# Optimization experiments

Hardware: AMD Instinct MI355X
Metric: run time of the kernel (lower is better)

The kernel has to match this reference:

```python
"""One inference step of a 2-layer hybrid decoder trunk (YOCO-style dual path).

Layer pattern (DEPTH layers, N_A = DEPTH // 2 pooling layers, then N_B = DEPTH - N_A MLA layers):
  A layer : h += pool_scale * GroupLinear(causal multi-scale mean pool(u) - u),  u = RMSNorm(h)
  B layer : h += MLA(RMSNorm(h)) attending to ONE shared compressed latent + rotary key,
            computed once from the stream after the last A layer (incl. its MLP and PLE add)
  every layer then: h += W2 relu(W1 RMSNorm(h))^2 ;  h += sigmoid(RMSNorm(h) Wg) * (p[i] Wp)
  final RMSNorm.

Inputs:
  x_prompt (BATCH, SEQ, D_MODEL), x_sample (DEC_BATCH, DEC_SEQ, D_MODEL)
  p_prompt (DEPTH, BATCH, SEQ, PLE_DIM), p_sample (DEPTH, DEC_BATCH, DEC_SEQ, PLE_DIM)
  state_pool (N_A, DEC_BATCH, POOL_BUF, D_MODEL): last POOL_BUF normalised pooling inputs
  cache_latent (N_POOL_PAGES, PAGE_SIZE, KV_RANK), cache_krope (N_POOL_PAGES, PAGE_SIZE, QK_ROPE): paged
  page_table (DEC_BATCH, PAST_LEN // PAGE_SIZE) int32, then the weights.

Returns the tuple
  (y_prompt (BATCH, SEQ, D_MODEL),
   y_sample (DEC_BATCH, DEC_SEQ, D_MODEL),
   pool_prompt (N_A, BATCH, POOL_BUF, D_MODEL),
   pool_sample (N_A, DEC_BATCH, POOL_BUF, D_MODEL),
   latent_prompt (BATCH, SEQ, KV_RANK), krope_prompt (BATCH, SEQ, QK_ROPE),
   latent_sample (DEC_BATCH, DEC_SEQ, KV_RANK), krope_sample (DEC_BATCH, DEC_SEQ, QK_ROPE))
"""
import math
import jax, jax.numpy as jnp
from jax import lax

D_MODEL = 1024
BATCH = 2
SEQ = 8192
DEPTH = 2
DEC_BATCH = 128
DEC_SEQ = 8
PAST_LEN = 8192
PAGE_SIZE = 128

N_A = DEPTH // 2
N_B = DEPTH - N_A
POOL_WINDOWS = (2, 4, 8, 16)
POOL_GROUPS = 4
POOL_GC = D_MODEL // POOL_GROUPS
POOL_BUF = max(POOL_WINDOWS) - 1
N_HEADS = D_MODEL // 128
Q_RANK = 3 * D_MODEL // 8
KV_RANK = D_MODEL // 4
QK_NOPE = 128
QK_ROPE = 64
V_DIM = 128
SM_SCALE = 1.0 / math.sqrt(QK_NOPE + QK_ROPE)
ROPE_THETA = 10000.0
D_FF = 4 * D_MODEL
PLE_DIM = 256
Q_BLOCK = 128
NORM_EPS = 1e-6
NEG_INF = -1e30


def _rmsnorm(x, g):
    xf = x.astype(jnp.float32)
    y = xf * lax.rsqrt(jnp.mean(xf * xf, axis=-1, keepdims=True) + NORM_EPS)
    return (y * g.astype(jnp.float32)).astype(x.dtype)


def _rope(x, pos):
    half = x.shape[-1] // 2
    inv_freq = jnp.power(ROPE_THETA, -jnp.arange(half, dtype=jnp.float32) / half)
    ang = pos.astype(jnp.float32)[:, None] * inv_freq[None, :]
    cos = jnp.cos(ang)[:, None, :]
    sin = jnp.sin(ang)[:, None, :]
    xf = x.astype(jnp.float32)
    x1, x2 = xf[..., :half], xf[..., half:]
    return jnp.concatenate([x1 * cos - x2 * sin, x2 * cos + x1 * sin], axis=-1).astype(x.dtype)


def _pool_mixer(u, buf, start_pos, w_grp, scale):
    T = u.shape[1]
    u_ext = jnp.concatenate([buf.astype(u.dtype), u], axis=1)
    cs = jnp.cumsum(u_ext.astype(jnp.float32), axis=1)
    cs = jnp.concatenate([jnp.zeros_like(cs[:, :1]), cs], axis=1)
    end = cs[:, POOL_BUF + 1:POOL_BUF + 1 + T]
    pos = start_pos + jnp.arange(T)
    uf = u.astype(jnp.float32)
    diffs = []
    for g, w in enumerate(POOL_WINDOWS):
        sl = slice(g * POOL_GC, (g + 1) * POOL_GC)
        win = end[..., sl] - cs[:, POOL_BUF + 1 - w:POOL_BUF + 1 - w + T, sl]
        cnt = jnp.minimum(pos + 1, w).astype(jnp.float32)[None, :, None]
        diffs.append(win / cnt - uf[..., sl])
    d = jnp.stack(diffs, axis=2).astype(u.dtype)
    mixed = jnp.einsum('btgc,gcd->btgd', d, w_grp).reshape(u.shape)
    return mixed * scale, u_ext[:, -POOL_BUF:]


def _shared_kv(h, pos, norm_kv, w_dkv, kv_norm):
    ckr = _rmsnorm(h, norm_kv) @ w_dkv
    c = _rmsnorm(ckr[..., :KV_RANK], kv_norm)
    kr = _rope(ckr[..., KV_RANK:][:, :, None, :], pos)[:, :, 0, :]
    return c, kr


def _mla_queries(u, pos, w_dq, q_norm, w_uq, w_uk):
    cq = _rmsnorm(u @ w_dq, q_norm)
    q = jnp.einsum('btr,rhe->bthe', cq, w_uq)
    q_lat = jnp.einsum('bthn,rhn->bthr', q[..., :QK_NOPE], w_uk)
    return q_lat, _rope(q[..., QK_NOPE:], pos)


def _latent_attend(q_lat, q_rope, parts):
    scores = []
    for c, kr, mask in parts:
        s = (jnp.einsum('bqhr,bkr->bhqk', q_lat, c)
             + jnp.einsum('bqhe,bke->bhqk', q_rope, kr)).astype(jnp.float32) * SM_SCALE
        if mask is not None:
            s = jnp.where(mask, s, NEG_INF)
        scores.append(s)
    probs = jax.nn.softmax(jnp.concatenate(scores, axis=-1), axis=-1)
    outs = []
    off = 0
    for c, _, _ in parts:
        n = c.shape[1]
        outs.append(jnp.einsum('bhqk,bkr->bqhr', probs[..., off:off + n].astype(c.dtype), c))
        off += n
    return sum(outs[1:], outs[0])


def _prompt_attention(q_lat, q_rope, c, kr):
    b, S = q_lat.shape[:2]
    nb = S // Q_BLOCK
    k_pos = jnp.arange(S)

    def blk(args):
        ql, qr, qpos = args
        mask = k_pos[None, :] <= qpos[:, None]
        return _latent_attend(ql, qr, [(c, kr, mask)])

    def split(a):
        return jnp.moveaxis(a.reshape((b, nb, Q_BLOCK) + a.shape[2:]), 1, 0)

    out = lax.map(blk, (split(q_lat), split(q_rope), k_pos.reshape(nb, Q_BLOCK)))
    return jnp.moveaxis(out, 0, 1).reshape((b, S) + out.shape[3:])


def _trunk(x, p, pool_state, past_c, past_kr, start_pos, w):
    T = x.shape[1]
    pos = start_pos + jnp.arange(T)
    h = x
    new_pool = []
    c = kr = None
    for i in range(DEPTH):
        u = _rmsnorm(h, w['norm_mix'][i])
        if i < N_A:
            mix, buf = _pool_mixer(u, pool_state[i], start_pos, w['pool_w'][i], w['pool_scale'][i])
            new_pool.append(buf)
        else:
            j = i - N_A
            q_lat, q_rope = _mla_queries(u, pos, w['w_dq'][j], w['q_norm'][j], w['w_uq'][j], w['w_uk'])
            if past_c is None:
                att = _prompt_attention(q_lat, q_rope, c, kr)
            else:
                causal = jnp.arange(T)[None, :] <= jnp.arange(T)[:, None]
                att = _latent_attend(q_lat, q_rope, [(past_c, past_kr, None), (c, kr, causal)])
            o = jnp.einsum('bqhr,rhv->bqhv', att, w['w_uv'])
            mix = jnp.einsum('bqhv,hvd->bqd', o, w['w_o'][j])
        h = h + mix
        a = jax.nn.relu(_rmsnorm(h, w['norm_mlp'][i]) @ w['w_up'][i])
        h = h + (a * a) @ w['w_down'][i]
        gate = jax.nn.sigmoid(_rmsnorm(h, w['norm_ple'][i]) @ w['w_ple_gate'][i])
        h = h + gate * (p[i] @ w['w_ple_proj'][i])
        if i == N_A - 1:
            c, kr = _shared_kv(h, pos, w['norm_kv'], w['w_dkv'], w['kv_norm'])
    return _rmsnorm(h, w['norm_final']), jnp.stack(new_pool), c, kr


def setup_inputs(seed: int = 0) -> dict:
    key = jax.random.key(seed)
    ks = iter(jax.random.split(key, 40))
    f32 = jnp.float32

    def nrm(shape, scale=1.0):
        return jax.random.normal(next(ks), shape, f32) * scale

    def gain(shape):
        return 1.0 + 0.1 * nrm(shape)

    n_pages = PAST_LEN // PAGE_SIZE
    n_pool = (DEC_BATCH * n_pages * 5) // 4
    page_table = jax.random.permutation(next(ks), n_pool)[:DEC_BATCH * n_pages]
    page_table = page_table.reshape(DEC_BATCH, n_pages).astype(jnp.int32)
    return {
        'x_prompt': nrm((BATCH, SEQ, D_MODEL)),
        'x_sample': nrm((DEC_BATCH, DEC_SEQ, D_MODEL)),
        'p_prompt': nrm((DEPTH, BATCH, SEQ, PLE_DIM)),
        'p_sample': nrm((DEPTH, DEC_BATCH, DEC_SEQ, PLE_DIM)),
        'state_pool': nrm((N_A, DEC_BATCH, POOL_BUF, D_MODEL)),
        'cache_latent': nrm((n_pool, PAGE_SIZE, KV_RANK)),
        'cache_krope': nrm((n_pool, PAGE_SIZE, QK_ROPE)),
        'page_table': page_table,
        'norm_mix': gain((DEPTH, D_MODEL)),
        'norm_mlp': gain((DEPTH, D_MODEL)),
        'norm_ple': gain((DEPTH, D_MODEL)),
        'pool_w': nrm((N_A, POOL_GROUPS, POOL_GC, POOL_GC), POOL_GC ** -0.5),
        'pool_scale': gain((N_A, D_MODEL)),
        'norm_kv': gain((D_MODEL,)),
        'w_dkv': nrm((D_MODEL, KV_RANK + QK_ROPE), D_MODEL ** -0.5),
        'kv_norm': gain((KV_RANK,)),
        'w_uk': nrm((KV_RANK, N_HEADS, QK_NOPE), KV_RANK ** -0.5),
        'w_uv': nrm((KV_RANK, N_HEADS, V_DIM), KV_RANK ** -0.5),
        'w_dq': nrm((N_B, D_MODEL, Q_RANK), D_MODEL ** -0.5),
        'q_norm': gain((N_B, Q_RANK)),
        'w_uq': nrm((N_B, Q_RANK, N_HEADS, QK_NOPE + QK_ROPE), Q_RANK ** -0.5),
        'w_o': nrm((N_B, N_HEADS, V_DIM, D_MODEL), (N_HEADS * V_DIM) ** -0.5),
        'w_up': nrm((DEPTH, D_MODEL, D_FF), D_MODEL ** -0.5),
        'w_down': nrm((DEPTH, D_FF, D_MODEL), D_FF ** -0.5),
        'w_ple_gate': nrm((DEPTH, D_MODEL, D_MODEL), D_MODEL ** -0.5),
        'w_ple_proj': nrm((DEPTH, PLE_DIM, D_MODEL), PLE_DIM ** -0.5),
        'norm_final': gain((D_MODEL,)),
    }


def reference(x_prompt, x_sample, p_prompt, p_sample, state_pool, cache_latent, cache_krope, page_table,
              norm_mix, norm_mlp, norm_ple, pool_w, pool_scale, norm_kv, w_dkv, kv_norm, w_uk, w_uv,
              w_dq, q_norm, w_uq, w_o, w_up, w_down, w_ple_gate, w_ple_proj, norm_final):
    w = dict(norm_mix=norm_mix, norm_mlp=norm_mlp, norm_ple=norm_ple, pool_w=pool_w,
             pool_scale=pool_scale, norm_kv=norm_kv, w_dkv=w_dkv, kv_norm=kv_norm, w_uk=w_uk,
             w_uv=w_uv, w_dq=w_dq, q_norm=q_norm, w_uq=w_uq, w_o=w_o, w_up=w_up, w_down=w_down,
             w_ple_gate=w_ple_gate, w_ple_proj=w_ple_proj, norm_final=norm_final)
    zero_pool = jnp.zeros((N_A, x_prompt.shape[0], POOL_BUF, D_MODEL), x_prompt.dtype)
    y_prompt, pool_prompt, latent_prompt, krope_prompt = _trunk(
        x_prompt, p_prompt, zero_pool, None, None, 0, w)
    b = page_table.shape[0]
    n_past = page_table.shape[1] * PAGE_SIZE
    past_c = cache_latent[page_table].reshape(b, n_past, KV_RANK)
    past_kr = cache_krope[page_table].reshape(b, n_past, QK_ROPE)
    y_sample, pool_sample, latent_sample, krope_sample = _trunk(
        x_sample, p_sample, state_pool, past_c, past_kr, PAST_LEN, w)
    return (y_prompt, y_sample, pool_prompt, pool_sample, latent_prompt, krope_prompt, latent_sample, krope_sample)
```

## Files before the change

kernel.hip:

```cpp
#include <hip/hip_runtime.h>
#include <cstdio>
#include <cstdint>

#ifndef MK_N_LAUNCHES
#define MK_N_LAUNCHES 1
#endif

#define GAS __attribute__((address_space(1)))
#define LAS __attribute__((address_space(3)))
typedef unsigned short bf16_t;
typedef short bf16x8 __attribute__((ext_vector_type(8)));
typedef float f32x4 __attribute__((ext_vector_type(4)));
typedef float f32x16 __attribute__((ext_vector_type(16)));
typedef unsigned u32x2 __attribute__((ext_vector_type(2)));
typedef unsigned u32x4 __attribute__((ext_vector_type(4)));

constexpr int D = 1024, FF = 4096, PLE = 256, SEQ = 8192, NBATCH = 2, DB = 128, DS = 8;
constexpr int MP = NBATCH * SEQ;
constexpr int MS = DB * DS;
constexpr int M = MP + MS;
constexpr int KVR = 256, ROPE = 64, QR = 384, NH = 8, NOPE = 128, VD = 128, QH = NOPE + ROPE;
constexpr int NDKVQ = 768;
constexpr int PAST = 8192, PAGE = 128, NPG = PAST / PAGE;
constexpr float EPS = 1e-6f;
constexpr float SM_SCALE = 0.07216878364870322f;
constexpr float LOG2E = 1.4426950408889634f;
constexpr float CEXP = SM_SCALE * LOG2E;
constexpr int NPOS = PAST + DS;

constexpr size_t O_Y = 0;
constexpr size_t O_PP = (size_t)M * D;
constexpr size_t O_PS = O_PP + (size_t)NBATCH * 15 * D;
constexpr size_t O_LP = O_PS + (size_t)DB * 15 * D;
constexpr size_t O_KP = O_LP + (size_t)MP * KVR;
constexpr size_t O_LS = O_KP + (size_t)MP * ROPE;
constexpr size_t O_KS = O_LS + (size_t)MS * KVR;
constexpr size_t O_END = O_KS + (size_t)MS * ROPE;

constexpr size_t al256(size_t x) { return (x + 255) / 256 * 256; }
constexpr size_t WS_CTL = 0, CTL_BYTES = 1u << 20;
constexpr size_t WS_WPOOL = CTL_BYTES;
constexpr size_t WS_WUP   = WS_WPOOL + al256((size_t)1024 * 256 * 2);
constexpr size_t WS_WDOWN = WS_WUP   + al256((size_t)2 * FF * D * 2);
constexpr size_t WS_WGATE = WS_WDOWN + al256((size_t)2 * FF * D * 2);
constexpr size_t WS_WPROJ = WS_WGATE + al256((size_t)2 * D * D * 2);
constexpr size_t WS_WDKVQ = WS_WPROJ + al256((size_t)2 * D * PLE * 2);
constexpr size_t WS_WUQ   = WS_WDKVQ + al256((size_t)NDKVQ * D * 2);
constexpr size_t WS_WUKT  = WS_WUQ   + al256((size_t)NH * QH * QR * 2);
constexpr size_t WS_WUVT  = WS_WUKT  + al256((size_t)1024 * 256 * 2);
constexpr size_t WS_WUVP  = WS_WUVT  + al256((size_t)1024 * 256 * 2);
constexpr size_t WS_WUKB  = WS_WUVP  + al256((size_t)1024 * 256 * 2);
constexpr size_t WS_WO    = WS_WUKB  + al256((size_t)1024 * 256 * 2);
constexpr size_t WS_CS    = WS_WO    + al256((size_t)D * D * 2);
constexpr size_t WS_RSTD0 = WS_CS    + al256((size_t)NPOS * 64 * 4);
constexpr size_t WS_DBUF  = WS_RSTD0 + al256((size_t)M * 4);
constexpr size_t WS_PB    = WS_DBUF  + al256((size_t)M * D * 2);
constexpr size_t WS_HBA   = WS_PB    + al256((size_t)2 * M * PLE * 2);
constexpr size_t WS_HBB   = WS_HBA   + al256((size_t)M * D * 2);
constexpr size_t WS_SSQ   = WS_HBB   + al256((size_t)M * D * 2);
constexpr size_t WS_ABUF  = WS_SSQ   + al256((size_t)6 * M * 16 * 4);
constexpr size_t WS_PROJ  = WS_ABUF  + al256((size_t)M * FF * 2);
constexpr size_t WS_RAW   = WS_PROJ  + al256((size_t)2 * M * D * 2);
constexpr size_t WS_CB    = WS_RAW   + al256((size_t)M * NDKVQ * 4);
constexpr size_t WS_KRBS  = WS_CB    + al256((size_t)M * KVR * 2);
constexpr size_t WS_CQB   = WS_KRBS  + al256((size_t)MS * ROPE * 2);
constexpr size_t WS_RSTDQ = WS_CQB   + al256((size_t)M * QR * 2);
constexpr size_t WS_QBUF  = WS_RSTDQ + al256((size_t)M * 4);
constexpr size_t WS_QS    = WS_QBUF  + al256((size_t)M * NH * QH * 2);
constexpr size_t WS_KFULL = WS_QS    + al256((size_t)MS * NH * 320 * 2);
constexpr size_t WS_VT    = WS_KFULL + al256((size_t)16 * SEQ * QH * 2);
constexpr size_t WS_OBUF  = WS_VT    + al256((size_t)16 * VD * SEQ * 2);
constexpr size_t WS_PART  = WS_OBUF  + al256((size_t)M * D * 2);
constexpr size_t WS_ML    = WS_PART  + al256((size_t)DB * 8 * 64 * 256 * 4);
constexpr size_t WS_END   = WS_ML    + al256((size_t)DB * 8 * 64 * 2 * 4);

constexpr int CW_BAR = 4096;

constexpr int RING_BYTES = 131072;
constexpr int LDS_BYTES = 147456;
constexpr int MISC_OFF = LDS_BYTES - 256;

typedef float f32x2 __attribute__((ext_vector_type(2)));
typedef __bf16 nbf16x2 __attribute__((ext_vector_type(2)));
__device__ __forceinline__ unsigned pk2(float lo, float hi) { const f32x2 v = {lo, hi}; return __builtin_bit_cast(unsigned, __builtin_convertvector(v, nbf16x2)); }
__device__ __forceinline__ unsigned f2bf(float f) { return pk2(f, 0.f) & 0xffffu; }
__device__ __forceinline__ float bf2f(unsigned short b) { return __builtin_bit_cast(float, ((unsigned)b) << 16); }
__device__ __forceinline__ f32x4 unpk4(u32x2 w) { f32x4 r; r.x = __builtin_bit_cast(float, w.x << 16); r.y = __builtin_bit_cast(float, w.x & 0xffff0000u); r.z = __builtin_bit_cast(float, w.y << 16); r.w = __builtin_bit_cast(float, w.y & 0xffff0000u); return r; }
__device__ __forceinline__ bf16x8 pack8(const float* v) { u32x4 w; w.x = pk2(v[0], v[1]); w.y = pk2(v[2], v[3]); w.z = pk2(v[4], v[5]); w.w = pk2(v[6], v[7]); return __builtin_bit_cast(bf16x8, w); }
__device__ __forceinline__ bf16x8 pack8v(f32x4 a, f32x4 b) { u32x4 w; w.x = pk2(a.x, a.y); w.y = pk2(a.z, a.w); w.z = pk2(b.x, b.y); w.w = pk2(b.z, b.w); return __builtin_bit_cast(bf16x8, w); }
__device__ __forceinline__ float wave_sum(float v) {
#pragma unroll
    for (int o = 1; o < 64; o <<= 1) v += __shfl_xor(v, o);
    return v;
}
__device__ __forceinline__ int crow(int r, int hi) { return (r & 3) + 8 * (r >> 2) + 4 * hi; }
#define LDS_WAIT() asm volatile("s_waitcnt lgkmcnt(0)" ::: "memory")
#define VM_WAIT() asm volatile("s_waitcnt vmcnt(0)" ::: "memory")

#define XB_TMO      128
#define XB_XCNT(j)  (256  + 64 * (j))
#define XB_XSUB(j)  (1280 + 64 * (j))
#define XB_XGEN(j)  (2304 + 64 * (j))
#define XB_TOP      3328
#define XB_TOPGEN   3392
#define XCD_BAR_WORDS 3456
#define XB_SPIN_CAP (1u << 18)
__device__ __forceinline__ unsigned xb_ld(unsigned* p)              { return __hip_atomic_load(p, __ATOMIC_RELAXED, __HIP_MEMORY_SCOPE_AGENT); }
__device__ __forceinline__ unsigned xb_add(unsigned* p, unsigned v) { return __hip_atomic_fetch_add(p, v, __ATOMIC_RELAXED, __HIP_MEMORY_SCOPE_AGENT); }
__device__ __forceinline__ unsigned xb_xcc_id() { return (unsigned)__builtin_amdgcn_s_getreg((3 << 11) | 20) & 0xFu; }
#define XB_SPIN(cond, bar) do { unsigned _sp = 0; while (cond) { __builtin_amdgcn_s_sleep(1); \
    if ((++_sp & 255u) == 0u) { if (xb_ld(&(bar)[XB_TMO])) break; if (_sp > XB_SPIN_CAP) { atomicAdd(&(bar)[XB_TMO], 1u); break; } } } } while (0)
struct XcdBarrier { unsigned* bar; unsigned x; volatile LAS unsigned* st; };
__device__ __forceinline__ XcdBarrier xcd_barrier_post(unsigned* bar, volatile LAS unsigned* st) {
    XcdBarrier b; b.bar = bar; b.x = xb_xcc_id(); b.st = st;
    if (threadIdx.x == 0) (void)xb_add(&bar[XB_XCNT(b.x)], 1u);
    return b;
}
__device__ __forceinline__ void xcd_barrier_complete(unsigned* bar, unsigned x, unsigned& nloc, unsigned& nx) {
    const unsigned G = gridDim.x * gridDim.y * gridDim.z;
    unsigned sum, cnt, mine, sp = 0u;
    for (;;) {
        sum = 0u; cnt = 0u; mine = 0u;
#pragma unroll
        for (unsigned j = 0; j < 16; ++j) { const unsigned c = xb_ld(&bar[XB_XCNT(j)]); sum += c; cnt += (c > 0u) ? 1u : 0u; mine = (j == x) ? c : mine; }
        if (sum == G) break;
        __builtin_amdgcn_s_sleep(1);
        if ((++sp & 255u) == 0u) { if (xb_ld(&bar[XB_TMO])) break; if (sp > XB_SPIN_CAP) { atomicAdd(&bar[XB_TMO], 1u); break; } }
    }
    nloc = mine > 0u ? mine : 1u; nx = cnt > 0u ? cnt : 1u;
// ... 679 lines not shown
            AT_VLD(fa, 0); AT_VLD(fb, 1); __builtin_amdgcn_sched_barrier(0);
            AT_VMM(fa, 0); __builtin_amdgcn_sched_barrier(0);
            AT_VLD(fa, 2); __builtin_amdgcn_sched_barrier(0);
            AT_VMM(fb, 1); __builtin_amdgcn_sched_barrier(0);
            AT_VLD(fb, 3); __builtin_amdgcn_sched_barrier(0);
            AT_VMM(fa, 2); __builtin_amdgcn_sched_barrier(0);
            AT_VMM(fb, 3);
#undef AT_VLD
#undef AT_VMM
        }
        if (j + 1 < NT) AT_WRITE(buf ^ 1);
        __syncthreads();
    }
#undef AT_LOAD
#undef AT_WRITE
    const float ltot = lrun + __shfl_xor(lrun, 32), inv = 1.0f / ltot;
    bf16_t* op = obuf + (size_t)(b * SEQ + trow) * D + h * VD + 4 * g;
#pragma unroll
    for (int vt = 0; vt < 4; ++vt)
#pragma unroll
        for (int jq = 0; jq < 4; ++jq) {
            u32x2 w; w.x = pk2(O[vt][4 * jq] * inv, O[vt][4 * jq + 1] * inv); w.y = pk2(O[vt][4 * jq + 2] * inv, O[vt][4 * jq + 3] * inv);
            *(u32x2*)(op + 32 * vt + 8 * jq) = w;
        }
}

typedef short s16x4 __attribute__((ext_vector_type(4)));
constexpr int SA_KR = 32768, SA_BUF = 32768 + 64 * 144, SA_QR = 2 * SA_BUF, SA_QI = SA_QR + 64 * 144, SA_QI_PITCH = 528, SA_OI = 69632;
static_assert(SA_OI >= 65536 + 1024 && SA_OI + 64 * SA_QI_PITCH <= MISC_OFF, "O image");
static_assert(SA_QI + 64 * SA_QI_PITCH <= MISC_OFF, "sample attention LDS");
__device__ __forceinline__ int sa_off(int row, int ch) { return 256 * row + 16 * (ch ^ (((row & 3) << 2) | ((row >> 2) & 3))); }
__device__ __forceinline__ void sattn_item(const Params& P, int b, int half, LAS unsigned char* lds, int tid, int wave, int lane) {
    unsigned char* ws = P.ws;
    const int r32 = lane & 31, g = lane >> 5;
    const bool is_cmp = wave < 4;
    const int qt = wave & 1, kb = (wave >> 1) & 1;
    const int ptv = ((const int*)P.in[I_PT])[b * NPG + half * 32 + (lane & 31)];
    const float* clat = P.in[I_CLAT]; const float* ckr = P.in[I_CKR];
#define SA_LOAD(S, h) do { const int pg_ = __builtin_amdgcn_readlane(ptv, (h) >> 2); const size_t prow_ = (size_t)pg_ * PAGE + (((h) & 3) << 5); \
        const char* lat_ = (const char*)(clat + prow_ * KVR); const char* kro_ = (const char*)(ckr + prow_ * ROPE); \
        _Pragma("unroll") for (int e = 0; e < 8; ++e) S[e] = *(const f32x4*)(lat_ + glb + e * 1024); \
        S[8] = *(const f32x4*)(kro_ + grb); S[9] = *(const f32x4*)(kro_ + grb + 1024); } while (0)
#define SA_PK4(v) ((u32x2){pk2((v).x, (v).y), pk2((v).z, (v).w)})
#define SA_WRITE(S, bufo, hh) do { \
        _Pragma("unroll") for (int e = 0; e < 8; ++e) *(LAS u32x2*)(lds + (bufo) + llb[e] + (hh) * 8192) = SA_PK4(S[e]); \
        _Pragma("unroll") for (int e = 0; e < 2; ++e) *(LAS u32x2*)(lds + (bufo) + lrb[e] + (hh) * 4608) = SA_PK4(S[8 + e]); asm volatile("" ::: "memory"); } while (0)
    __syncthreads();
    *(LAS u32x4*)(lds + SA_QR + (tid >> 3) * 144 + (tid & 7) * 16) = *(const u32x4*)((const bf16_t*)(ws + WS_QS) + ((size_t)b * 64 + (tid >> 3)) * 320 + KVR + (tid & 7) * 8);
    {
      const bf16_t* qn = (const bf16_t*)(ws + WS_QBUF) + (size_t)(MP + b * DS + (r32 & 7)) * (NH * QH) + wave * QH + 8 * g;
      bf16x8 an[8];
#pragma unroll
      for (int ks = 0; ks < 8; ++ks) { u32x4 z = {0u, 0u, 0u, 0u}; if (r32 < DS) z = *(const u32x4*)(qn + 16 * ks); an[ks] = __builtin_bit_cast(bf16x8, z); }
      const bf16_t* wk = (const bf16_t*)(ws + WS_WUKB) + (size_t)r32 * 1024 + wave * NOPE + 8 * g;
#pragma unroll 2
      for (int nt = 0; nt < 8; ++nt) {
          f32x16 acc;
#pragma unroll
          for (int i = 0; i < 16; ++i) acc[i] = 0.f;
#pragma unroll
          for (int ks = 0; ks < 8; ++ks) acc = __builtin_amdgcn_mfma_f32_32x32x16_bf16(an[ks], *(const bf16x8*)(wk + (size_t)(32 * nt) * 1024 + 16 * ks), acc, 0, 0, 0);
#pragma unroll
          for (int i = 0; i < 4; ++i) *(LAS bf16_t*)(lds + SA_QI + ((i + 4 * g) * 8 + wave) * SA_QI_PITCH + (32 * nt + r32) * 2) = (bf16_t)f2bf(acc[i]);
      } }
    __syncthreads();
#define SA_KLD(ks) do { const int o0_ = ((ks) < 16) ? (((ks) >> 3) * 16384 + krow + 32 * (((ks) & 7) ^ (x_ >> 1))) : (krope + 32 * ((ks) - 16)); \
        ka_[(ks) & 3] = *(const LAS bf16x8*)(kb_ + o0_); \
        qa_[(ks) & 3] = ((ks) < 16) ? *(const LAS bf16x8*)(qil + 32 * (ks)) : *(const LAS bf16x8*)(qrl + 32 * ((ks) - 16)); } while (0)
#define SA_VLD(dst, vt) do { const LAS unsigned char* vb_ = kb_ + ((vt) >> 2) * 16384 + 8192 * kb; \
        const int c0_ = 4 * ((vt) & 3) + 2 * vsub + (p_ >> 1); \
        const int blo_ = 256 * (4 * gg + q_) + 16 * (c0_ ^ ((q_ << 2) | gg)) + 8 * (p_ & 1); \
        const int bhi_ = 256 * (4 * gg + q_ + 8) + 16 * (c0_ ^ ((q_ << 2) | (gg + 2))) + 8 * (p_ & 1); \
        _Pragma("unroll") for (int s2 = 0; s2 < 2; ++s2) { \
            const s16x4 lo_ = __builtin_amdgcn_ds_read_tr16_b64_v4i16((LAS s16x4*)(vb_ + blo_ + 4096 * s2)); \
            const s16x4 hi_ = __builtin_amdgcn_ds_read_tr16_b64_v4i16((LAS s16x4*)(vb_ + bhi_ + 4096 * s2)); \
            dst[s2] = (bf16x8){lo_[0], lo_[1], lo_[2], lo_[3], hi_[0], hi_[1], hi_[2], hi_[3]}; } } while (0)
#define SA_VMM(src, vt) do { _Pragma("unroll") for (int s2 = 0; s2 < 2; ++s2) O[vt] = __builtin_amdgcn_mfma_f32_32x32x16_bf16(src[s2], pf[s2], O[vt], 0, 0, 0); } while (0)
#define SA_COMPUTE(j, bufo) do { \
        const LAS unsigned char* kb_ = lds + (bufo); \
        f32x16 S0; \
        _Pragma("unroll") for (int i = 0; i < 16; ++i) S0[i] = 0.f; \
        int r32v = r32; asm volatile("" : "+v"(r32v)); \
        const int x_ = ((r32v & 3) << 2) | ((r32v >> 2) & 3); \
        const int krow = 256 * (r32v + 32 * kb) + 16 * ((g ^ x_) & 1), krope = SA_KR + (r32v + 32 * kb) * 144 + g * 16; \
        const LAS unsigned char* qrl = lds + SA_QR + (32 * qt + r32v) * 144 + g * 16; const LAS unsigned char* qil = lds + SA_QI + (32 * qt + r32v) * SA_QI_PITCH + g * 16; \
        bf16x8 ka_[4], qa_[4]; \
        SA_KLD(0); SA_KLD(1); SA_KLD(2); \
        _Pragma("unroll") for (int ks = 0; ks < 20; ++ks) { \
            if (ks + 3 < 20) SA_KLD(ks + 3); \
            __builtin_amdgcn_sched_barrier(0); \
            S0 = __builtin_amdgcn_mfma_f32_32x32x16_bf16(ka_[ks & 3], qa_[ks & 3], S0, 0, 0, 0); \
            __builtin_amdgcn_sched_barrier(0); } \
        if ((j) == 64) { const int tok = (32 * qt + r32) >> 3; asm volatile("" ::: "memory"); \
            _Pragma("unroll") for (int i = 0; i < 16; ++i) { const int key = 32 * kb + crow(i, g); if (key > tok || key >= DS) S0[i] = -1e30f; } } \
        float mx = S0[0]; \
        _Pragma("unroll") for (int i = 1; i < 16; ++i) mx = fmaxf(mx, S0[i]); \
        mx = fmaxf(mx, __shfl_xor(mx, 32)) * CEXP; \
        if (__any(mx > mrun + 11.5f)) { const float mnew = fmaxf(mrun, mx), alpha = __builtin_amdgcn_exp2f(mrun - mnew); mrun = mnew; lrun *= alpha; \
            _Pragma("unroll") for (int vt = 0; vt < 8; ++vt) _Pragma("unroll") for (int i = 0; i < 16; ++i) O[vt][i] *= alpha; } \
        int lnv = lane; asm volatile("" : "+v"(lnv)); \
        const int li = lnv & 15, q_ = li >> 2, p_ = li & 3, vsub = (lnv >> 4) & 1, gg = lnv >> 5; \
        bf16x8 fa_[2], fb_[2]; \
        SA_VLD(fa_, 0); SA_VLD(fb_, 1);                        \
        float ps = 0.f; \
        _Pragma("unroll") for (int i = 0; i < 16; ++i) { S0[i] = __builtin_amdgcn_exp2f(S0[i] * CEXP - mrun); ps += S0[i]; } \
        lrun += ps; \
        bf16x8 pf[2]; \
        { float tmp[8]; \
          _Pragma("unroll") for (int s2 = 0; s2 < 2; ++s2) { \
            _Pragma("unroll") for (int i = 0; i < 8; ++i) tmp[i] = S0[8 * s2 + i]; \
            pf[s2] = pack8(tmp); } } \
        __builtin_amdgcn_sched_barrier(0); \
        SA_VMM(fa_, 0); __builtin_amdgcn_sched_barrier(0); SA_VLD(fa_, 2); __builtin_amdgcn_sched_barrier(0); \
        SA_VMM(fb_, 1); __builtin_amdgcn_sched_barrier(0); SA_VLD(fb_, 3); __builtin_amdgcn_sched_barrier(0); \
// ... 43 lines not shown
            if (g == 0) { ml[q * 2] = mm; ml[q * 2 + 1] = lt; }
#pragma unroll
            for (int vt = 0; vt < 8; ++vt) {
                float o[16];
#pragma unroll
                for (int i = 0; i < 16; ++i) o[i] = O[vt][i] * a0 + xo[(vt * 16 + i) * 64 + lane] * a1;
#pragma unroll
                for (int jq = 0; jq < 4; ++jq) { u32x2 w; w.x = pk2(o[4 * jq], o[4 * jq + 1]); w.y = pk2(o[4 * jq + 2], o[4 * jq + 3]);
                    *(LAS u32x2*)(lds + SA_OI + q * SA_QI_PITCH + (32 * vt + 8 * jq + 4 * g) * 2) = w; }
            }
        }
    } else {
        unsigned glb, grb, llb[8], lrb[2];
        { const int w4_ = wave - 4;
          glb = (unsigned)(8 * w4_ * 1024 + 16 * lane); grb = (unsigned)(8 * w4_ * 256 + 16 * lane);
#pragma unroll
          for (int e = 0; e < 8; ++e) { const int x_ = ((e & 3) << 2) | ((2 * w4_ + (e >> 2)) & 3);
              llb[e] = (unsigned)((lane >> 5) * 16384 + 256 * (8 * w4_ + e) + 16 * ((((lane & 31) >> 1)) ^ x_) + 8 * (lane & 1)); }
#pragma unroll
          for (int e = 0; e < 2; ++e) lrb[e] = (unsigned)(SA_KR + (8 * w4_ + 4 * e + (lane >> 4)) * 144 + 8 * (lane & 15)); }
        f32x4 s0[10], s1[10], s2[10], s3[10];
        SA_LOAD(s0, 0); SA_LOAD(s1, 1); SA_LOAD(s2, 2); SA_LOAD(s3, 3);
        SA_WRITE(s0, 0, 0); SA_LOAD(s0, 4); SA_WRITE(s1, 0, 1); SA_LOAD(s1, 5);
        SA_BAR();
        for (int j = 0; j < 62; j += 2) {
            SA_LOADER(j, s2, s3, SA_BUF);
            SA_BAR();
            SA_LOADER(j + 1, s0, s1, 0);
            SA_BAR();
        }
        SA_LOADER(62, s2, s3, SA_BUF);
        SA_BAR();
        SA_TAIL64(0);
        SA_BAR();
        if (half == 1) SA_BAR();
        SA_BAR();
    }
#undef SA_BAR
#undef SA_LOAD
#undef SA_WRITE
#undef SA_PK4
#undef SA_COMPUTE
#undef SA_KLD
#undef SA_VLD
#undef SA_VMM
#undef SA_LOADER
#undef SA_TAIL64

    float* parto = (float*)(ws + WS_PART) + (size_t)(b * 2 + half) * 64 * 128;
    __syncthreads();
    { bf16x8 ao[16];
#pragma unroll
      for (int ks = 0; ks < 16; ++ks) { u32x4 z = {0u, 0u, 0u, 0u}; if (r32 < DS) z = *(const LAS u32x4*)(lds + SA_OI + (r32 * 8 + wave) * SA_QI_PITCH + (16 * ks + 8 * g) * 2); ao[ks] = __builtin_bit_cast(bf16x8, z); }
      const bf16_t* wv = (const bf16_t*)(ws + WS_WUVP) + (size_t)(wave * VD + r32) * KVR + 8 * g;
#pragma unroll 2
      for (int nt = 0; nt < 4; ++nt) {
          f32x16 acc;
#pragma unroll
          for (int i = 0; i < 16; ++i) acc[i] = 0.f;
#pragma unroll
          for (int ks = 0; ks < 16; ++ks) acc = __builtin_amdgcn_mfma_f32_32x32x16_bf16(ao[ks], *(const bf16x8*)(wv + (size_t)(32 * nt) * KVR + 16 * ks), acc, 0, 0, 0);
#pragma unroll
          for (int i = 0; i < 4; ++i) parto[(size_t)((i + 4 * g) * 8 + wave) * 128 + 32 * nt + r32] = acc[i];
      } }
}

template <int W>
__device__ __forceinline__ void pool_chunk(const float* __restrict__ xr, int rvb, f32x4 gn, int col, int t0, bf16_t* __restrict__ drow) {
    f32x4 ring[W - 1]; f32x4 sum = {0.f, 0.f, 0.f, 0.f};
#pragma unroll
    for (int i = W - 1; i >= 1; --i) { f32x4 u = {0.f, 0.f, 0.f, 0.f};
        if (t0 - i >= 0) u = *(const f32x4*)(xr - (size_t)i * D + col) * __builtin_bit_cast(float, __builtin_amdgcn_readlane(rvb, 15 - i));
        ring[(W - 1 - i) % (W - 1)] = u; sum += u; }
#pragma unroll
    for (int r = 0; r < 16; ++r) {
        const f32x4 u = *(const f32x4*)(xr + (size_t)r * D + col) * __builtin_bit_cast(float, __builtin_amdgcn_readlane(rvb, 15 + r));
        sum += u;
        const int t = t0 + r; const float icnt = 1.0f / (float)((t + 1) < W ? (t + 1) : W);
        const f32x4 dd = (sum * icnt - u) * gn;
        u32x2 o; o.x = pk2(dd.x, dd.y); o.y = pk2(dd.z, dd.w);
        *(u32x2*)(drow + (size_t)r * D + col) = o;
        sum -= ring[r % (W - 1)]; ring[r % (W - 1)] = u;
    }
}
constexpr int NPH = 17;
__global__ void __launch_bounds__(512, 2) yoco_fwd(Params P) {
    extern __shared__ __attribute__((aligned(16))) unsigned char lds_raw[];
    LAS unsigned char* lds = (LAS unsigned char*)lds_raw;
    volatile LAS unsigned* MISC = (volatile LAS unsigned*)(lds + MISC_OFF);
    const int tid = threadIdx.x, lane = tid & 63, wave = __builtin_amdgcn_readfirstlane(tid >> 6);
    const int G = gridDim.x; const int bx = blockIdx.x; const int vcu = (G % 8 == 0) ? (bx % 8) * (G / 8) + bx / 8 : bx;
    unsigned char* ws = P.ws; float* out = P.out;
    for (int u = tid; u < 64; u += 512) MISC[u] = 0u;
    __syncthreads();
    XcdBarrier bar; bar.bar = (unsigned*)(ws + WS_CTL) + CW_BAR; bar.x = 0; bar.st = nullptr;
    if (MK_N_LAUNCHES == 1) bar = xcd_barrier_post((unsigned*)(ws + WS_CTL) + CW_BAR, MISC + 8);
    const int lo = P.ph_lo, hi = P.ph_hi;
#ifndef PH_MASK
#define PH_MASK 0xFFFFFFFFu
#endif
#define IN(k) (((PH_MASK >> (k)) & 1u) && lo <= (k) && (k) < hi)
#define SEAM(k) do { if (IN(k) && IN((k) + 1)) xcd_barrier(bar); } while (0)
#define SEAM2(k, kn) do { if (IN(k) && IN(kn)) xcd_barrier(bar); } while (0)
    const int gw = vcu * 8 + wave, NGW = G * 8;
    const int gtid = vcu * 512 + tid, NGT = G * 512;

#define wpool ((bf16_t*)(ws + WS_WPOOL))
#define wup ((bf16_t*)(ws + WS_WUP))
#define wdown ((bf16_t*)(ws + WS_WDOWN))
#define wgate ((bf16_t*)(ws + WS_WGATE))
#define wproj ((bf16_t*)(ws + WS_WPROJ))
#define wdkvq ((bf16_t*)(ws + WS_WDKVQ))
#define wuq ((bf16_t*)(ws + WS_WUQ))
#define wukt ((bf16_t*)(ws + WS_WUKT))
#define wuvt ((bf16_t*)(ws + WS_WUVT))
#define wukb ((bf16_t*)(ws + WS_WUKB))
#define wo ((bf16_t*)(ws + WS_WO))
#define cs ((float*)(ws + WS_CS))
#define rstd0 ((float*)(ws + WS_RSTD0))
#define dbuf ((bf16_t*)(ws + WS_DBUF))
#define pb ((bf16_t*)(ws + WS_PB))
#define hbA ((bf16_t*)(ws + WS_HBA))
#define hbB ((bf16_t*)(ws + WS_HBB))
#define ssq ((float*)(ws + WS_SSQ))
#define abuf ((bf16_t*)(ws + WS_ABUF))
#define proj ((bf16_t*)(ws + WS_PROJ))
#define craw ((float*)(ws + WS_RAW))
#define ssqc ((float*)(ws + WS_RAW + (size_t)M * KVR * 4))
#define ssqq ((float*)(ws + WS_RAW + (size_t)M * KVR * 4 + (size_t)M * 16))
#define cb ((bf16_t*)(ws + WS_CB))
#define krbs ((bf16_t*)(ws + WS_KRBS))
#define cqb ((bf16_t*)(ws + WS_CQB))
#define qbuf ((bf16_t*)(ws + WS_QBUF))
#define qs ((bf16_t*)(ws + WS_QS))
#define kfull ((bf16_t*)(ws + WS_KFULL))
#define vt ((bf16_t*)(ws + WS_VT))
#define obuf ((bf16_t*)(ws + WS_OBUF))
    constexpr size_t SSQ_V = (size_t)M * 16;

    if (IN(0)) {
        LAS float* scr = (LAS float*)(lds + wave * 16384);
        int it = gw;
#define TI(W_, ks_, K_, N_, WT_, ro_) { const int n_items = ((K_) / 64) * ((N_) / 32); for (; it < n_items; it += NGW) transpose_item(W_, ks_, K_, N_, WT_, ro_, scr, it, lane); it -= n_items; }
        TI(P.in[I_POOLW] + 0 * 65536, nullptr, 256, 256, wpool, 0) TI(P.in[I_POOLW] + 1 * 65536, nullptr, 256, 256, wpool, 256)
        TI(P.in[I_POOLW] + 2 * 65536, nullptr, 256, 256, wpool, 512) TI(P.in[I_POOLW] + 3 * 65536, nullptr, 256, 256, wpool, 768)
        TI(P.in[I_WUP], P.in[I_NMLP], D, FF, wup, 0) TI(P.in[I_WUP] + (size_t)D * FF, P.in[I_NMLP] + D, D, FF, wup + (size_t)FF * D, 0)
        TI(P.in[I_WDOWN], nullptr, FF, D, wdown, 0) TI(P.in[I_WDOWN] + (size_t)D * FF, nullptr, FF, D, wdown + (size_t)FF * D, 0)
        TI(P.in[I_WGATE], P.in[I_NPLE], D, D, wgate, 0) TI(P.in[I_WGATE] + (size_t)D * D, P.in[I_NPLE] + D, D, D, wgate + (size_t)D * D, 0)
        TI(P.in[I_WPROJ], nullptr, PLE, D, wproj, 0) TI(P.in[I_WPROJ] + (size_t)PLE * D, nullptr, PLE, D, wproj + (size_t)PLE * D, 0)
        { const int n_items = (D / 64) * (320 / 32); for (; it < n_items; it += NGW) transpose_item<2>(P.in[I_WDKV], P.in[I_NKV], D, 320, wdkvq, 0, scr, it, lane); it -= n_items; }
        TI(P.in[I_WDQ], P.in[I_NMIX] + D, D, QR, wdkvq, 320)
        { const int n_items = (QR / 64) * (NH * QH / 32); for (; it < n_items; it += NGW) transpose_item<1>(P.in[I_WUQ], P.in[I_QN], QR, NH * QH, wuq, 0, scr, it, lane); it -= n_items; }
        TI(P.in[I_WUK], P.in[I_KVN], KVR, 1024, wukt, 0) TI(P.in[I_WUV], P.in[I_KVN], KVR, 1024, wuvt, 0) TI(P.in[I_WUV], nullptr, KVR, 1024, (bf16_t*)(ws + WS_WUVP), 0)
        TI(P.in[I_WO], nullptr, D, D, wo, 0)
#undef TI
        for (int i = gtid; i < 64 * D / 8; i += NGT) *(u32x4*)(wdkvq + (size_t)704 * D + (size_t)i * 8) = (u32x4){0u, 0u, 0u, 0u};
        for (int i = gtid; i < 256 * 1024 / 8; i += NGT) { const f32x4 a = *(const f32x4*)(P.in[I_WUK] + (size_t)i * 8), c = *(const f32x4*)(P.in[I_WUK] + (size_t)i * 8 + 4); *(bf16x8*)(wukb + (size_t)i * 8) = pack8v(a, c); }
        for (int i = gtid; i < NPOS * 32; i += NGT) { const int pos = i >> 5, f = i & 31; const double inv = exp2(-(double)f * (13.287712379549449 / 32.0)); const double ang = (double)pos * inv;
            double sn, cn; sincos(ang, &sn, &cn); cs[(size_t)pos * 64 + f] = (float)cn; cs[(size_t)pos * 64 + 32 + f] = (float)sn; }
        for (int i = gtid; i < 2 * M * PLE / 8; i += NGT) { const int li = i / (M * PLE / 8), r8 = i % (M * PLE / 8); const size_t e = (size_t)r8 * 8; const int row = (int)(e / PLE), c = (int)(e % PLE);
            const float* src = row < MP ? P.in[I_PP] + ((size_t)li * MP + row) * PLE + c : P.in[I_PS] + ((size_t)li * MS + (row - MP)) * PLE + c;
            *(bf16x8*)(pb + ((size_t)li * M + row) * PLE + c) = pack8v(*(const f32x4*)src, *(const f32x4*)(src + 4)); }
        for (int row0 = gw; row0 < M; row0 += 2 * NGW) {
            f32x4 v[2][4];
#pragma unroll
            for (int rr = 0; rr < 2; ++rr) { const int row = row0 + rr * NGW; if (row < M) { const float* xr = row < MP ? P.in[I_XP] + (size_t)row * D : P.in[I_XS] + (size_t)(row - MP) * D;
#pragma unroll
                for (int j = 0; j < 4; ++j) v[rr][j] = ((const f32x4*)xr)[lane + 64 * j]; } }
#pragma unroll
            for (int rr = 0; rr < 2; ++rr) { const int row = row0 + rr * NGW; if (row < M) {
                float s = 0.f;
#pragma unroll
                for (int j = 0; j < 4; ++j) s += (v[rr][j].x * v[rr][j].x + v[rr][j].y * v[rr][j].y) + (v[rr][j].z * v[rr][j].z + v[rr][j].w * v[rr][j].w);
                const float rstd = 1.0f / sqrtf(wave_sum(s) * (1.0f / D) + EPS);
                if (lane == 0) rstd0[row] = rstd;
                float* po = nullptr;
                if (row < MP) { const int b = row >> 13, t = row & (SEQ - 1); if (t >= SEQ - 15) po = out + O_PP + ((size_t)b * 15 + (t - (SEQ - 15))) * D; }
                else { const int rs_ = row - MP, b = rs_ >> 3, t = rs_ & 7; po = out + O_PS + ((size_t)b * 15 + 7 + t) * D; }
                if (po) {
#pragma unroll
                    for (int j = 0; j < 4; ++j) { const f32x4 gn = ((const f32x4*)P.in[I_NMIX])[lane + 64 * j]; ((f32x4*)po)[lane + 64 * j] = v[rr][j] * rstd * gn; } }
            } }
        }
        for (int i = gtid; i < DB * 7 * D / 4; i += NGT) { const int b = i / (7 * D / 4), r = (i / (D / 4)) % 7, c = i % (D / 4);
            ((f32x4*)(out + O_PS + ((size_t)b * 15 + r) * D))[c] = ((const f32x4*)(P.in[I_SPOOL] + ((size_t)b * 15 + 8 + r) * D))[c]; }
    }
    SEAM2(0, 2);
    if (IN(2)) {
#ifndef SUBM
#define SUBM 7
#endif
        { SgH<0> E{P.in[I_XS], P.in[I_POOLSC], nullptr, nullptr, nullptr, hbA, ssq + 0 * SSQ_V};
          for (int u = vcu; u < 256; u += G) {
              const int mt = u >> 4, gq = (u & 15) >> 2, w = 2 << gq, col = 256 * gq + 4 * lane, bs = mt * 8 + wave;
              const float* sp = P.in[I_SPOOL] + (size_t)bs * 15 * D; const float* xs0 = P.in[I_XS] + (size_t)(bs * DS) * D;
              const float rv = (lane < DS) ? rstd0[MP + bs * DS + lane] : 0.f;
              const f32x4 gn = *(const f32x4*)(P.in[I_NMIX] + col);
#pragma unroll
              for (int t = 0; t < DS; ++t) {
                  const f32x4 u0 = *(const f32x4*)(xs0 + (size_t)t * D + col) * __shfl(rv, t); f32x4 sum = u0, hist = {0.f, 0.f, 0.f, 0.f};
#pragma unroll
                  for (int i = 1; i < 16; ++i) if (i < w) { const int tt = t - i;
                      if (tt >= 0) sum += *(const f32x4*)(xs0 + (size_t)tt * D + col) * __shfl(rv, tt >= 0 ? tt : 0);
                      else hist += *(const f32x4*)(sp + (size_t)(15 + tt) * D + col); }
                  const f32x4 dd = (sum * gn + hist) / (float)w - u0 * gn;
                  u32x2 o; o.x = pk2(dd.x, dd.y); o.y = pk2(dd.z, dd.w);
                  *(u32x2*)(dbuf + (size_t)(MP + bs * DS + t) * D + col) = o;
              }
              asm volatile("s_waitcnt vmcnt(0)" ::: "memory"); __syncthreads();
              sk_gemm(lds, dbuf + (size_t)(MP + 64 * mt) * D + 256 * gq, D, wpool + (size_t)(64 * (u & 15)) * 256, 256, 64 * mt, 64 * (u & 15), u & 15, E, tid, wave, lane); } }
// ... 22 lines not shown
          pg8::gemm_phase(lds, g, S, E); }
        if (SUBM & 4) { pg8::Gemm g{pb + (size_t)M * PLE, wproj + (size_t)PLE * D, MP, D, PLE, PLE, 0}; pg8::StaticOrder S; S.init(MP, D, G, bx);
          EpiBf E{proj + (size_t)M * D, D};
          pg8::gemm_phase(lds, g, S, E); }
    }
    SEAM(2);
    if (IN(3)) {
        { SgUp E{ssq + 0 * SSQ_V, abuf}; for (int u = vcu; u < 1024; u += G) sk_gemm(lds, hbA + (size_t)(MP + 64 * (u & 15)) * D, D, wup + (size_t)(64 * (u >> 4)) * D, D, 64 * (u & 15), 64 * (u >> 4), 0, E, tid, wave, lane); }
        pg8::Gemm g{hbA, wup, MP, FF, D, D, 0}; pg8::StaticOrder S; S.init(MP, FF, G, bx); EpiUp E{ssq + 0 * SSQ_V, abuf}; pg8::gemm_phase(lds, g, S, E); }
    SEAM(3);
    if (IN(4)) {
        { SgH<1> E{nullptr, nullptr, nullptr, nullptr, hbA, hbB, ssq + 1 * SSQ_V}; for (int u = vcu; u < 256; u += G) sk_gemm(lds, abuf + (size_t)(MP + 64 * (u >> 4)) * FF, FF, wdown + (size_t)(64 * (u & 15)) * FF, FF, 64 * (u >> 4), 64 * (u & 15), u & 15, E, tid, wave, lane); }
        pg8::Gemm g{abuf, wdown, MP, D, FF, FF, 0}; pg8::StaticOrder S; S.init(MP, D, G, bx);
        EpiH<1> E{nullptr, nullptr, nullptr, nullptr, nullptr, hbA, hbB, ssq + 1 * SSQ_V}; pg8::gemm_phase(lds, g, S, E); }
    SEAM(4);
    if (IN(5)) {
        { SgH<2> E{nullptr, nullptr, ssq + 1 * SSQ_V, proj, hbB, hbA, ssq + 2 * SSQ_V}; for (int u = vcu; u < 256; u += G) sk_gemm(lds, hbB + (size_t)(MP + 64 * (u >> 4)) * D, D, wgate + (size_t)(64 * (u & 15)) * D, D, 64 * (u >> 4), 64 * (u & 15), u & 15, E, tid, wave, lane); }
        pg8::Gemm g{hbB, wgate, MP, D, D, D, 0}; pg8::StaticOrder S; S.init(MP, D, G, bx);
        EpiH<2> E{nullptr, nullptr, nullptr, ssq + 1 * SSQ_V, proj, hbB, hbA, ssq + 2 * SSQ_V}; pg8::gemm_phase(lds, g, S, E); }
    SEAM(5);
    if (IN(6)) {
        pg8::Gemm g{hbA, wdkvq, M, NDKVQ, D, D, 0}; pg8::StaticOrder S; S.init(M, NDKVQ, G, bx); EpiDkvq E{ssq + 2 * SSQ_V, cs, craw, cb, cqb, ssqc, ssqq, out, kfull, krbs}; pg8::gemm_phase(lds, g, S, E); }
    SEAM2(6, 8);
    if (IN(8)) {
        if (SUBM & 1) { pg8::Gemm g{cqb, wuq, M, NH * QH, QR, QR, 0}; pg8::StaticOrder S; S.init(M, NH * QH, G, bx); EpiQ E{ssqq, cs, qbuf, qs}; pg8::gemm_phase(lds, g, S, E); }
        if (SUBM & 2) { pg8::Gemm g{cb, wukt, MP, 1024, KVR, KVR, 0}; pg8::StaticOrder S; S.init(MP, 1024, G, (bx + 128) % G); EpiKup E{kfull, ssqc}; pg8::gemm_phase(lds, g, S, E); }
        if (SUBM & 4) { pg8::Gemm g{wuvt, cb, 1024, MP, KVR, KVR, 0}; pg8::StaticOrder S; S.init(1024, MP, G, (bx + 128) % G); EpiVup E{vt, ssqc}; pg8::gemm_phase(lds, g, S, E); }
        { const f32x4 kvn = ((const f32x4*)P.in[I_KVN])[lane];
          for (int row0 = 2 * gw; row0 < M; row0 += 2 * NGW) {
              f32x4 c4[2], p4[2];
#pragma unroll
              for (int e = 0; e < 2; ++e) { c4[e] = ((const f32x4*)(craw + (size_t)(row0 + e) * KVR))[lane]; p4[e] = *(const f32x4*)(ssqc + (size_t)(row0 + e) * 4); }
#pragma unroll
              for (int e = 0; e < 2; ++e) { const int row = row0 + e; const bool isp = row < MP;
                  const float rc = 1.0f / sqrtf(((p4[e].x + p4[e].y) + (p4[e].z + p4[e].w)) * (1.0f / KVR) + EPS);
                  const f32x4 cn = c4[e] * rc * kvn;
                  float* lo_ = isp ? out + O_LP + (size_t)row * KVR : out + O_LS + (size_t)(row - MP) * KVR;
                  ((f32x4*)lo_)[lane] = cn;
                  if (!isp) { u32x2 o; o.x = pk2(cn.x, cn.y); o.y = pk2(cn.z, cn.w); ((u32x2*)(cb + (size_t)row * KVR))[lane] = o; } } } }
    }
    SEAM2(8, 10);
    if (IN(10)) {
        const bool sfirst = (bx >> 3) & 1;
        if (sfirst) for (int it = vcu; it < 2 * DB; it += G) sattn_item(P, it >> 1, it & 1, lds, tid, wave, lane);
        for (int u = vcu; u < 256; u += G) {
            const int bh = u >> 4, p = u & 15;
            attn_prompt_unit(qbuf, kfull, vt, obuf, bh >> 3, bh & 7, 31 - p, lds, tid, wave, lane);
            attn_prompt_unit(qbuf, kfull, vt, obuf, bh >> 3, bh & 7, p, lds, tid, wave, lane);
        }
        if (!sfirst) for (int it = vcu; it < 2 * DB; it += G) sattn_item(P, it >> 1, it & 1, lds, tid, wave, lane);
    }
    SEAM2(10, 12);
    if (IN(12)) {
        { SgH<1> E{nullptr, nullptr, nullptr, nullptr, hbA, hbB, ssq + 3 * SSQ_V}; const SgALoadComb AL{(const float*)(ws + WS_PART), (const float*)(ws + WS_ML)};
          for (int u = vcu; u < 256; u += G) sg_gemm_l<4, 1>(lds, AL, 0, wo, D, u, E, tid, wave, lane); }
        pg8::Gemm g{obuf, wo, MP, D, D, D, 0}; pg8::StaticOrder S; S.init(MP, D, G, bx);
        EpiH<1> E{nullptr, nullptr, nullptr, nullptr, nullptr, hbA, hbB, ssq + 3 * SSQ_V}; pg8::gemm_phase(lds, g, S, E); }
    SEAM(12);
    if (IN(13)) {
        { SgUp E{ssq + 3 * SSQ_V, abuf}; for (int u = vcu; u < 1024; u += G) sk_gemm(lds, hbB + (size_t)(MP + 64 * (u & 15)) * D, D, wup + (size_t)FF * D + (size_t)(64 * (u >> 4)) * D, D, 64 * (u & 15), 64 * (u >> 4), 0, E, tid, wave, lane); }
        pg8::Gemm g{hbB, wup + (size_t)FF * D, MP, FF, D, D, 0}; pg8::StaticOrder S; S.init(MP, FF, G, bx); EpiUp E{ssq + 3 * SSQ_V, abuf}; pg8::gemm_phase(lds, g, S, E); }
    SEAM(13);
    if (IN(14)) {
        { SgH<1> E{nullptr, nullptr, nullptr, nullptr, hbB, hbA, ssq + 4 * SSQ_V}; for (int u = vcu; u < 256; u += G) sk_gemm(lds, abuf + (size_t)(MP + 64 * (u >> 4)) * FF, FF, wdown + (size_t)FF * D + (size_t)(64 * (u & 15)) * FF, FF, 64 * (u >> 4), 64 * (u & 15), u & 15, E, tid, wave, lane); }
        pg8::Gemm g{abuf, wdown + (size_t)FF * D, MP, D, FF, FF, 0}; pg8::StaticOrder S; S.init(MP, D, G, bx);
        EpiH<1> E{nullptr, nullptr, nullptr, nullptr, nullptr, hbB, hbA, ssq + 4 * SSQ_V}; pg8::gemm_phase(lds, g, S, E); }
    SEAM(14);
    if (IN(15)) {
        { SgH<2> E{nullptr, nullptr, ssq + 4 * SSQ_V, proj + (size_t)M * D, hbA, hbB, ssq + 5 * SSQ_V}; for (int u = vcu; u < 256; u += G) sk_gemm(lds, hbA + (size_t)(MP + 64 * (u >> 4)) * D, D, wgate + (size_t)D * D + (size_t)(64 * (u & 15)) * D, D, 64 * (u >> 4), 64 * (u & 15), u & 15, E, tid, wave, lane); }
        pg8::Gemm g{hbA, wgate + (size_t)D * D, MP, D, D, D, 0}; pg8::StaticOrder S; S.init(MP, D, G, bx);
        EpiH<2> E{nullptr, nullptr, nullptr, ssq + 4 * SSQ_V, proj + (size_t)M * D, hbA, hbB, ssq + 5 * SSQ_V}; pg8::gemm_phase(lds, g, S, E); }
    SEAM(15);
    if (IN(16)) {
        f32x4 gn[4];
#pragma unroll
        for (int j = 0; j < 4; ++j) gn[j] = ((const f32x4*)P.in[I_NFIN])[lane + 64 * j];
        for (int row0 = 4 * gw; row0 < M; row0 += 4 * NGW) {
            u32x2 hv[4][4]; float sp[4];
#pragma unroll
            for (int e = 0; e < 4; ++e) { sp[e] = (lane < 16) ? ssq[5 * SSQ_V + (size_t)(row0 + e) * 16 + lane] : 0.f;
#pragma unroll
                for (int j = 0; j < 4; ++j) hv[e][j] = ((const u32x2*)(hbB + (size_t)(row0 + e) * D))[lane + 64 * j]; }
#pragma unroll
            for (int e = 0; e < 4; ++e) { const float rstd = 1.0f / sqrtf(wave_sum(sp[e]) * (1.0f / D) + EPS);
#pragma unroll
                for (int j = 0; j < 4; ++j) ((f32x4*)(out + O_Y + (size_t)(row0 + e) * D))[lane + 64 * j] = unpk4(hv[e][j]) * rstd * gn[j]; }
        }
    }
#undef IN
#undef SEAM
#undef SEAM2
#undef wpool
#undef wup
#undef wdown
#undef wgate
#undef wproj
#undef wdkvq
#undef wuq
#undef wukt
#undef wuvt
#undef wukb
#undef wo
#undef cs
#undef rstd0
#undef dbuf
#undef pb
#undef hbA
#undef hbB
// ... 42 lines not shown
```

Measured before the change: 1.595 ms.

## Pre-swizzle W_UK/W_UV into MFMA fragment order and merge split-attention partials in-kernel

W_UK and W_UV are repacked at setup into lane-contiguous MFMA fragment order, so the decode attention's per-head up-projections read each B fragment with one contiguous wave load instead of strided rows. The second of each batch's two split halves now combines the two partial outputs via an atomic arrival counter. It writes the normalised bf16 result into obuf. The output-projection decode GEMM can then use the plain sk_gemm path rather than a loader that combines partials. This adds an agent-scope atomic, fences and an extra LDS barrier per attention item. The counter in the control area must be reset between launches.

```diff
diff --git a/kernel.hip b/kernel.hip
--- a/kernel.hip
+++ b/kernel.hip
@@ -75,6 +75,7 @@
 constexpr size_t WS_END   = WS_ML    + al256((size_t)DB * 8 * 64 * 2 * 4);
 
 constexpr int CW_BAR = 4096;
+constexpr int CW_SCNT = 16384;
 
 constexpr int RING_BYTES = 131072;
 constexpr int LDS_BYTES = 147456;
@@ -860,14 +861,14 @@
       bf16x8 an[8];
 #pragma unroll
       for (int ks = 0; ks < 8; ++ks) { u32x4 z = {0u, 0u, 0u, 0u}; if (r32 < DS) z = *(const u32x4*)(qn + 16 * ks); an[ks] = __builtin_bit_cast(bf16x8, z); }
-      const bf16_t* wk = (const bf16_t*)(ws + WS_WUKB) + (size_t)r32 * 1024 + wave * NOPE + 8 * g;
+      const bf16_t* wk = (const bf16_t*)(ws + WS_WUKB) + (size_t)wave * (64 * 512) + lane * 8;
 #pragma unroll 2
       for (int nt = 0; nt < 8; ++nt) {
           f32x16 acc;
 #pragma unroll
           for (int i = 0; i < 16; ++i) acc[i] = 0.f;
 #pragma unroll
-          for (int ks = 0; ks < 8; ++ks) acc = __builtin_amdgcn_mfma_f32_32x32x16_bf16(an[ks], *(const bf16x8*)(wk + (size_t)(32 * nt) * 1024 + 16 * ks), acc, 0, 0, 0);
+          for (int ks = 0; ks < 8; ++ks) acc = __builtin_amdgcn_mfma_f32_32x32x16_bf16(an[ks], *(const bf16x8*)(wk + (nt * 8 + ks) * 512), acc, 0, 0, 0);
 #pragma unroll
           for (int i = 0; i < 4; ++i) *(LAS bf16_t*)(lds + SA_QI + ((i + 4 * g) * 8 + wave) * SA_QI_PITCH + (32 * nt + r32) * 2) = (bf16_t)f2bf(acc[i]);
       } }
@@ -1017,17 +1018,39 @@
     { bf16x8 ao[16];
 #pragma unroll
       for (int ks = 0; ks < 16; ++ks) { u32x4 z = {0u, 0u, 0u, 0u}; if (r32 < DS) z = *(const LAS u32x4*)(lds + SA_OI + (r32 * 8 + wave) * SA_QI_PITCH + (16 * ks + 8 * g) * 2); ao[ks] = __builtin_bit_cast(bf16x8, z); }
-      const bf16_t* wv = (const bf16_t*)(ws + WS_WUVP) + (size_t)(wave * VD + r32) * KVR + 8 * g;
+      const bf16_t* wv = (const bf16_t*)(ws + WS_WUVP) + (size_t)wave * (64 * 512) + lane * 8;
 #pragma unroll 2
       for (int nt = 0; nt < 4; ++nt) {
           f32x16 acc;
 #pragma unroll
           for (int i = 0; i < 16; ++i) acc[i] = 0.f;
 #pragma unroll
-          for (int ks = 0; ks < 16; ++ks) acc = __builtin_amdgcn_mfma_f32_32x32x16_bf16(ao[ks], *(const bf16x8*)(wv + (size_t)(32 * nt) * KVR + 16 * ks), acc, 0, 0, 0);
+          for (int ks = 0; ks < 16; ++ks) acc = __builtin_amdgcn_mfma_f32_32x32x16_bf16(ao[ks], *(const bf16x8*)(wv + (nt * 16 + ks) * 512), acc, 0, 0, 0);
 #pragma unroll
           for (int i = 0; i < 4; ++i) parto[(size_t)((i + 4 * g) * 8 + wave) * 128 + 32 * nt + r32] = acc[i];
       } }
+    volatile LAS unsigned* flag = (volatile LAS unsigned*)(lds + MISC_OFF) + 16;
+    asm volatile("s_waitcnt vmcnt(0)" ::: "memory");
+    __syncthreads();
+    if (tid == 0) {
+        __builtin_amdgcn_fence(__ATOMIC_RELEASE, "agent");
+        asm volatile("s_waitcnt vmcnt(0)" ::: "memory");
+        const unsigned old = __hip_atomic_fetch_add((unsigned*)(ws + WS_CTL) + CW_SCNT + 64 * b, 1u, __ATOMIC_RELAXED, __HIP_MEMORY_SCOPE_AGENT);
+        if (old == 1u) { __builtin_amdgcn_fence(__ATOMIC_ACQUIRE, "agent"); asm volatile("s_waitcnt vmcnt(0)" ::: "memory"); }
+        flag[0] = old;
+    }
+    __syncthreads();
+    if (flag[0] == 1u) {
+        const int q = tid >> 3, v0 = (tid & 7) * 16, tok = q >> 3, h = q & 7;
+        const float* mlb = (const float*)(ws + WS_ML) + ((size_t)(b * 2) * 64 + q) * 2; const float* pab = (const float*)(ws + WS_PART) + ((size_t)(b * 2) * 64 + q) * 128 + v0;
+        const float m0 = mlb[0], l0 = mlb[1], m1 = mlb[128], l1 = mlb[129], mx = fmaxf(m0, m1);
+        float w0 = __builtin_amdgcn_exp2f(m0 - mx), w1 = __builtin_amdgcn_exp2f(m1 - mx); const float inv = 1.0f / (w0 * l0 + w1 * l1); w0 *= inv; w1 *= inv;
+        f32x4 a[4];
+#pragma unroll
+        for (int c = 0; c < 4; ++c) a[c] = *(const f32x4*)(pab + 4 * c) * w0 + *(const f32x4*)(pab + 64 * 128 + 4 * c) * w1;
+        bf16_t* od = (bf16_t*)(ws + WS_OBUF) + (size_t)(MP + b * DS + tok) * D + h * VD + v0;
+        *(bf16x8*)od = pack8v(a[0], a[1]); *(bf16x8*)(od + 8) = pack8v(a[2], a[3]);
+    }
 }
 
 template <int W>
@@ -1116,11 +1139,19 @@
         { const int n_items = (D / 64) * (320 / 32); for (; it < n_items; it += NGW) transpose_item<2>(P.in[I_WDKV], P.in[I_NKV], D, 320, wdkvq, 0, scr, it, lane); it -= n_items; }
         TI(P.in[I_WDQ], P.in[I_NMIX] + D, D, QR, wdkvq, 320)
         { const int n_items = (QR / 64) * (NH * QH / 32); for (; it < n_items; it += NGW) transpose_item<1>(P.in[I_WUQ], P.in[I_QN], QR, NH * QH, wuq, 0, scr, it, lane); it -= n_items; }
-        TI(P.in[I_WUK], P.in[I_KVN], KVR, 1024, wukt, 0) TI(P.in[I_WUV], P.in[I_KVN], KVR, 1024, wuvt, 0) TI(P.in[I_WUV], nullptr, KVR, 1024, (bf16_t*)(ws + WS_WUVP), 0)
+        TI(P.in[I_WUK], P.in[I_KVN], KVR, 1024, wukt, 0) TI(P.in[I_WUV], P.in[I_KVN], KVR, 1024, wuvt, 0)
         TI(P.in[I_WO], nullptr, D, D, wo, 0)
 #undef TI
         for (int i = gtid; i < 64 * D / 8; i += NGT) *(u32x4*)(wdkvq + (size_t)704 * D + (size_t)i * 8) = (u32x4){0u, 0u, 0u, 0u};
-        for (int i = gtid; i < 256 * 1024 / 8; i += NGT) { const f32x4 a = *(const f32x4*)(P.in[I_WUK] + (size_t)i * 8), c = *(const f32x4*)(P.in[I_WUK] + (size_t)i * 8 + 4); *(bf16x8*)(wukb + (size_t)i * 8) = pack8v(a, c); }
+        for (int i = gtid; i < 256 * 1024 / 8; i += NGT) { const int ln = i & 63, ks = (i >> 6) & 7, nt = (i >> 9) & 7, h = i >> 12;
+            const float* sp = P.in[I_WUK] + (size_t)(32 * nt + (ln & 31)) * 1024 + h * NOPE + 16 * ks + 8 * (ln >> 5);
+            *(bf16x8*)(wukb + (size_t)i * 8) = pack8v(*(const f32x4*)sp, *(const f32x4*)(sp + 4)); }
+        for (int i = gtid; i < 256 * 1024 / 8; i += NGT) { const int ln = i & 63, ks = (i >> 6) & 15, nt = (i >> 10) & 3, h = i >> 12;
+            const float* sp = P.in[I_WUV] + (size_t)(16 * ks + 8 * (ln >> 5)) * 1024 + h * VD + 32 * nt + (ln & 31);
+            float t[8];
+#pragma unroll
+            for (int e = 0; e < 8; ++e) t[e] = sp[(size_t)e * 1024];
+            *(bf16x8*)((bf16_t*)(ws + WS_WUVP) + (size_t)i * 8) = pack8(t); }
         for (int i = gtid; i < NPOS * 32; i += NGT) { const int pos = i >> 5, f = i & 31; const double inv = exp2(-(double)f * (13.287712379549449 / 32.0)); const double ang = (double)pos * inv;
             double sn, cn; sincos(ang, &sn, &cn); cs[(size_t)pos * 64 + f] = (float)cn; cs[(size_t)pos * 64 + 32 + f] = (float)sn; }
         for (int i = gtid; i < 2 * M * PLE / 8; i += NGT) { const int li = i / (M * PLE / 8), r8 = i % (M * PLE / 8); const size_t e = (size_t)r8 * 8; const int row = (int)(e / PLE), c = (int)(e % PLE);
@@ -1249,8 +1280,8 @@
     }
     SEAM2(10, 12);
     if (IN(12)) {
-        { SgH<1> E{nullptr, nullptr, nullptr, nullptr, hbA, hbB, ssq + 3 * SSQ_V}; const SgALoadComb AL{(const float*)(ws + WS_PART), (const float*)(ws + WS_ML)};
-          for (int u = vcu; u < 256; u += G) sg_gemm_l<4, 1>(lds, AL, 0, wo, D, u, E, tid, wave, lane); }
+        { SgH<1> E{nullptr, nullptr, nullptr, nullptr, hbA, hbB, ssq + 3 * SSQ_V};
+          for (int u = vcu; u < 256; u += G) sk_gemm(lds, obuf + (size_t)(MP + 64 * (u >> 4)) * D, D, wo + (size_t)(64 * (u & 15)) * D, D, 64 * (u >> 4), 64 * (u & 15), u & 15, E, tid, wave, lane); }
         pg8::Gemm g{obuf, wo, MP, D, D, D, 0}; pg8::StaticOrder S; S.init(MP, D, G, bx);
         EpiH<1> E{nullptr, nullptr, nullptr, nullptr, nullptr, hbA, hbB, ssq + 3 * SSQ_V}; pg8::gemm_phase(lds, g, S, E); }
     SEAM(12);
```

After: 1.565 ms. About the same (-1.9%).
